# Kernel optimization log

Measured on AMD Instinct MI355X. Metric: run time of the kernel, lower is better.

Reference implementation:

```python
"""Hybrid streaming-encoder trunk: DEPTH layers of parallel head groups (Hymba style).

Each layer is one mixer sub-layer:
  h = RMSNorm(x);  p = h @ W_in (one combined projection, columns split among groups)
  x <- x + W_out @ concat_g[ silu(gate_g) * mixer_g(p_g) ]
Five head groups of width GROUP_WIDTH (=256) each, mixing width D_MIX = 1280:
  A forgetting attention (FoX), B stick-breaking attention, C HGRN2 gated linear
  recurrence, D multi-scale causal pooling, E cross-attention into memory tokens.
Inputs:  x (BATCH, SEQ, D_MODEL), mem (BATCH, N_MEM, D_MODEL), per-layer parameters
         stacked on a leading DEPTH axis.
Output:  (BATCH, SEQ, D_MODEL).
"""
import jax
import jax.numpy as jnp
from jax import lax
import numpy as np

D_MODEL = 1024
BATCH = 32
SEQ = 2048
DEPTH = 2

CHUNK = 64
N_MEM = 256
GROUP_WIDTH = D_MODEL // 4
N_GROUPS = 5
D_MIX = N_GROUPS * GROUP_WIDTH
N_HEADS = 4
HEAD_DIM = GROUP_WIDTH // N_HEADS
POOL_WINDOWS = (2, 4, 8, 16)
POOL_CH = GROUP_WIDTH // len(POOL_WINDOWS)
Q_BLOCK = 128
EPS = 1e-6
NEG_BIG = -1e30
LB_FLOOR = 1e-30
IN_SPLITS = (GROUP_WIDTH,) * 4 + (N_HEADS,) + (GROUP_WIDTH,) * 12
D_IN = sum(IN_SPLITS)


F32 = jnp.float32


def _rms(x, g):
    xf = x.astype(F32)
    y = xf * lax.rsqrt(jnp.mean(xf * xf, axis=-1, keepdims=True) + EPS)
    return (y * g.astype(F32)).astype(x.dtype)


def _split_heads(t):
    b, s, _ = t.shape
    return t.reshape(b, s, N_HEADS, HEAD_DIM).transpose(0, 2, 1, 3)


def _merge_heads(t):
    b, h, s, d = t.shape
    return t.transpose(0, 2, 1, 3).reshape(b, s, h * d)


def _forgetting_attention(q, k, v, log_f):
    s_len = q.shape[2]
    c = jnp.cumsum(log_f, axis=-1)
    scale = HEAD_DIM ** -0.5
    outs = []
    for i in range(s_len // Q_BLOCK):
        t0, t1 = i * Q_BLOCK, (i + 1) * Q_BLOCK
        logits = jnp.einsum('bhtd,bhsd->bhts', q[:, :, t0:t1], k[:, :, :t1]).astype(F32) * scale
        logits = logits + c[:, :, t0:t1, None] - c[:, :, None, :t1]
        mask = jnp.arange(t1)[None, :] <= jnp.arange(t0, t1)[:, None]
        probs = jax.nn.softmax(jnp.where(mask, logits, NEG_BIG), axis=-1)
        outs.append(jnp.einsum('bhts,bhsd->bhtd', probs.astype(v.dtype), v[:, :, :t1]))
    return jnp.concatenate(outs, axis=2)


def _stick_breaking_attention(q, k, v):
    s_len = q.shape[2]
    scale = HEAD_DIM ** -0.5
    outs = []
    for i in range(s_len // Q_BLOCK):
        t0, t1 = i * Q_BLOCK, (i + 1) * Q_BLOCK
        z = jnp.einsum('bhtd,bhsd->bhts', q[:, :, t0:t1], k[:, :, :t1]).astype(F32) * scale
        mask = jnp.arange(t1)[None, :] < jnp.arange(t0, t1)[:, None]
        log_one_minus = jnp.where(mask, jax.nn.log_sigmoid(-z), 0.0)
        log_between = lax.cumsum(log_one_minus, axis=3, reverse=True) - log_one_minus
        log_w = jnp.where(mask, jax.nn.log_sigmoid(z) + log_between, NEG_BIG)
        weights = jnp.where(mask, jnp.exp(log_w), 0.0)
        outs.append(jnp.einsum('bhts,bhsd->bhtd', weights.astype(v.dtype), v[:, :, :t1]))
    return jnp.concatenate(outs, axis=2)


def _hgrn2(q, k, v, log_f):
    b, h, s_len, dk = q.shape
    dv = v.shape[-1]
    n_chunks = s_len // CHUNK

    def chunks(t):
        return t.astype(F32).reshape(b, h, n_chunks, CHUNK, t.shape[-1]).transpose(2, 0, 1, 3, 4)

    causal = jnp.tril(jnp.ones((CHUNK, CHUNK), dtype=bool))[:, :, None]

    def step(state, inp):
        qc, kc, vc, gc = inp
        bcum = jnp.cumsum(gc, axis=2)
        o_inter = jnp.einsum('bhtd,bhde->bhte', qc * jnp.exp(bcum), state)
        diff = bcum[:, :, :, None, :] - bcum[:, :, None, :, :]
        decay = jnp.where(causal, jnp.exp(jnp.where(causal, diff, 0.0)), 0.0)
        scores = jnp.einsum('bhtd,bhsd,bhtsd->bhts', qc, kc, decay)
        o_intra = jnp.einsum('bhts,bhse->bhte', scores, vc)
        b_last = bcum[:, :, -1, :]
        state = jnp.exp(b_last)[..., None] * state + jnp.einsum(
            'bhsd,bhse->bhde', kc * jnp.exp(b_last[:, :, None, :] - bcum), vc)
        return state, o_inter + o_intra

    state0 = jnp.zeros((b, h, dk, dv), F32)
    _, o = lax.scan(step, state0, (chunks(q), chunks(k), chunks(v), chunks(log_f)))
    return o.transpose(1, 2, 0, 3, 4).reshape(b, h, s_len, dv)


def _pool_mixer(u, w, scale):
    b, s_len, _ = u.shape
    n_g = len(POOL_WINDOWS)
    uf = u.astype(F32).reshape(b, s_len, n_g, POOL_CH)
    cs = jnp.cumsum(uf, axis=1)
    cs = jnp.concatenate([jnp.zeros_like(cs[:, :1]), cs], axis=1)
    pos = jnp.arange(1, s_len + 1, dtype=F32)
    means = []
    for gi, win in enumerate(POOL_WINDOWS):
        c = cs[:, :, gi]
        hi = c[:, 1:]
        lo = jnp.pad(c[:, :s_len + 1 - win], ((0, 0), (win - 1, 0), (0, 0)))
        means.append((hi - lo) / jnp.minimum(pos, win)[None, :, None])
    pooled = jnp.stack(means, axis=2)
    y = jnp.einsum('bsgc,gcd->bsgd', pooled - uf, w.astype(F32))
    y = y * scale.astype(F32).reshape(n_g, POOL_CH)
    return y.reshape(b, s_len, GROUP_WIDTH)


def _memory_attention(q, mem, mem_norm_g, mem_w_kv, q_norm, k_norm):
    mn = _rms(mem, mem_norm_g)
    kv = jnp.einsum('bmd,dn->bmn', mn, mem_w_kv)
    k, v = jnp.split(kv, 2, axis=-1)
    qh = _rms(_split_heads(q), q_norm)
    kh = _rms(_split_heads(k), k_norm)
    vh = _split_heads(v)
    logits = jnp.einsum('bhtd,bhmd->bhtm', qh, kh).astype(F32) * (HEAD_DIM ** -0.5)
    probs = jax.nn.softmax(logits, axis=-1)
    return _merge_heads(jnp.einsum('bhtm,bhmd->bhtd', probs.astype(vh.dtype), vh))


def _hybrid_layer(x, mem, norm_g, w_in, fox_f_bias, fox_q_norm, fox_k_norm, lower_bound,
                  hgrn_out_norm, pool_w, pool_scale, mem_norm_g, mem_w_kv, mem_q_norm,
                  mem_k_norm, w_out):
    h = _rms(x, norm_g)
    proj = jnp.einsum('bsd,dn->bsn', h, w_in)
    split_points = np.cumsum(IN_SPLITS)[:-1].tolist()
    (fq, fk, fv, fg, ff, sq, sk, sv, sg, hq, hf, hi, hg, pv, pg, mq, mg) = jnp.split(
        proj, split_points, axis=-1)

    log_f_fox = jax.nn.log_sigmoid((ff + fox_f_bias).astype(F32)).transpose(0, 2, 1)
    qa = _rms(_split_heads(fq), fox_q_norm)
    ka = _rms(_split_heads(fk), fox_k_norm)
    out_a = _merge_heads(_forgetting_attention(qa, ka, _split_heads(fv), log_f_fox))

    out_b = _merge_heads(_stick_breaking_attention(_split_heads(sq), _split_heads(sk), _split_heads(sv)))

    lb = lower_bound.astype(F32)
    hf32 = hf.astype(F32)
    log_lb = jnp.log(jnp.maximum(lb, LB_FLOOR))
    log_f_h = jnp.logaddexp(log_lb, jnp.log1p(-lb) + jax.nn.log_sigmoid(hf32))
    k_h = (1.0 - lb) * jax.nn.sigmoid(-hf32)
    oc = _hgrn2(_split_heads(jax.nn.silu(hq)), _split_heads(k_h), _split_heads(hi), _split_heads(log_f_h))
    oc = _rms(oc, hgrn_out_norm.reshape(N_HEADS, 1, HEAD_DIM))
    out_c = _merge_heads(oc)

    out_d = _pool_mixer(pv, pool_w, pool_scale)

    out_e = _memory_attention(mq, mem, mem_norm_g, mem_w_kv, mem_q_norm, mem_k_norm)

    mixed = jnp.concatenate([
        out_a.astype(x.dtype) * jax.nn.silu(fg),
        out_b.astype(x.dtype) * jax.nn.silu(sg),
        out_c.astype(x.dtype) * jax.nn.silu(hg),
        out_d.astype(x.dtype) * jax.nn.silu(pg),
        out_e.astype(x.dtype) * jax.nn.silu(mg),
    ], axis=-1)
    return x + jnp.einsum('bsn,nd->bsd', mixed, w_out).astype(x.dtype)


def setup_inputs(seed: int = 0) -> dict:
    key = jax.random.key(seed)
    ks = jax.random.split(key, 16)

    def nrm(k, shape, scale):
        return scale * jax.random.normal(k, shape, F32)

    return {
        "x": nrm(ks[0], (BATCH, SEQ, D_MODEL), 1.0),
        "mem": nrm(ks[1], (BATCH, N_MEM, D_MODEL), 1.0),
        "norm_g": 1.0 + nrm(ks[2], (DEPTH, D_MODEL), 0.02),
        "w_in": nrm(ks[3], (DEPTH, D_MODEL, D_IN), D_MODEL ** -0.5),
        "fox_f_bias": nrm(ks[4], (DEPTH, N_HEADS), 0.1),
        "fox_q_norm": 1.0 + nrm(ks[5], (DEPTH, HEAD_DIM), 0.02),
        "fox_k_norm": 1.0 + nrm(ks[6], (DEPTH, HEAD_DIM), 0.02),
        "hgrn_lb_logits": nrm(ks[7], (DEPTH, GROUP_WIDTH), 0.5),
        "hgrn_out_norm": 1.0 + nrm(ks[8], (DEPTH, GROUP_WIDTH), 0.02),
        "pool_w": nrm(ks[9], (DEPTH, len(POOL_WINDOWS), POOL_CH, POOL_CH), POOL_CH ** -0.5),
        "pool_scale": 1.0 + nrm(ks[10], (DEPTH, GROUP_WIDTH), 0.1),
        "mem_norm_g": 1.0 + nrm(ks[11], (DEPTH, D_MODEL), 0.02),
        "mem_w_kv": nrm(ks[12], (DEPTH, D_MODEL, 2 * GROUP_WIDTH), D_MODEL ** -0.5),
        "mem_q_norm": 1.0 + nrm(ks[13], (DEPTH, HEAD_DIM), 0.02),
        "mem_k_norm": 1.0 + nrm(ks[14], (DEPTH, HEAD_DIM), 0.02),
        "w_out": nrm(ks[15], (DEPTH, D_MIX, D_MODEL), D_MIX ** -0.5),
    }


def reference(x, mem, norm_g, w_in, fox_f_bias, fox_q_norm, fox_k_norm, hgrn_lb_logits,
              hgrn_out_norm, pool_w, pool_scale, mem_norm_g, mem_w_kv, mem_q_norm,
              mem_k_norm, w_out):
    p = jax.nn.softmax(hgrn_lb_logits.astype(F32), axis=0)
    lower_bounds = jnp.clip(jnp.cumsum(p, axis=0) - p[0:1], 0.0, 1.0 - 1e-6)
    for l in range(DEPTH):
        x = _hybrid_layer(x, mem, norm_g[l], w_in[l], fox_f_bias[l], fox_q_norm[l], fox_k_norm[l],
                          lower_bounds[l], hgrn_out_norm[l], pool_w[l], pool_scale[l],
                          mem_norm_g[l], mem_w_kv[l], mem_q_norm[l], mem_k_norm[l], w_out[l])
    return x
```

## Files before the change

kernel.hip:

```cpp
#include <hip/hip_runtime.h>
#include <hip/hip_cooperative_groups.h>
#include <cstdio>
#include <cstdint>
namespace cg = cooperative_groups;
namespace pg8 {
#define PG8_LAS __attribute__((address_space(3)))
typedef unsigned short bf16_t;
typedef short bf16x8 __attribute__((ext_vector_type(8)));
typedef float f32x4 __attribute__((ext_vector_type(4)));
typedef unsigned u32x4 __attribute__((ext_vector_type(4)));
constexpr int BM = 256, BK = 64, HALF = 128, HTB = HALF * BK * 2  , STAGE_BYTES = 8 * HTB, NXCD = 8, WGM = 8;

__host__ __device__ __forceinline__ int lds_byte(int r, int c) { const int st = (r >> 4) * 2 + (c >> 5), rr = r & 15, cc = c & 31, ob = rr * 64 + cc * 2; return st * 1024 + (ob ^ (((ob >> 9) & 1) << 5)); }
__host__ __device__ __forceinline__ void stage_rc(int b, int& R, int& C) { const int st = b / 1024, sb = b % 1024, swz = sb ^ (((sb >> 9) & 1) << 5); R = (st >> 1) * 16 + swz / 64; C = (st & 1) * 32 + (swz % 64) / 2; }
__host__ __device__ __forceinline__ int perm32(int rho) { const int n = rho >> 4, i = rho & 15; return 8 * (i >> 2) + 4 * n + (i & 3); }

struct Unit { int pm, pn; };
struct Gemm { const bf16_t* A; const bf16_t* Bt; int M, N, K; };

struct StaticOrder {
    int nM, nN, nwg, G, c;
    __host__ __device__ void init(int M, int N, int G_, int c_) { nM = M / BM; nN = N / BM; nwg = nM * nN; G = G_; c = c_; }
    __host__ __device__ bool next(int i, Unit& u) const {
        const long L = (long)i * G + c; if (L >= nwg) return false;
        int wgid = (int)L; { const int q = nwg / NXCD, r = nwg % NXCD, xcd = wgid % NXCD, off = wgid / NXCD; wgid = (xcd < r ? xcd * (q + 1) : r * (q + 1) + (xcd - r) * q) + off; }
        const int nig = WGM * nN, gid = wgid / nig, fm = gid * WGM, gsz = (nM - fm) < WGM ? (nM - fm) : WGM;
        u.pm = fm + ((wgid % nig) % gsz); u.pn = (wgid % nig) / gsz; return true;
    }
    __device__ __forceinline__ void a_ready(const Unit&) const {}
    __device__ __forceinline__ void done(const Unit&) const {}
};

__device__ __forceinline__ unsigned cvt_pk_bf16(float lo, float hi) { unsigned r; asm volatile("v_cvt_pk_bf16_f32 %0, %1, %2" : "=v"(r) : "v"(lo), "v"(hi)); return r; }
typedef float f32x2 __attribute__((ext_vector_type(2)));
__device__ __forceinline__ f32x2 gelu_pk(f32x2 v) {
    const f32x2 av = __builtin_elementwise_abs(v), d = av * 0.2316418882f + 1.0f;
    f32x2 t; t.x = __builtin_amdgcn_rcpf(d.x); t.y = __builtin_amdgcn_rcpf(d.y);
    f32x2 q = t * 0.5307027145f + (-0.7265760135f); q = q * t + 0.7107068705f; q = q * t + (-0.142248368f); q = q * t + 0.127414796f; q = q * t;
    const f32x2 s = (v * v) * (-0.72134752044f);
    f32x2 e; e.x = __builtin_amdgcn_exp2f(s.x); e.y = __builtin_amdgcn_exp2f(s.y);
    const f32x2 m = v * (q * e), r = v - m;
    f32x2 o; o.x = v.x < 0.f ? m.x : r.x; o.y = v.y < 0.f ? m.y : r.y; return o;
}

template <int ACT  > struct EpiBf16 {
    static constexpr bool PERM = true, AFTER_DRAIN = false; static_assert(ACT == 0 || ACT == 1, "EpiBf16: ACT is 0 (none) or 1 (gelu_pk)");
    bf16_t* O; int ldc; const float* bias; int split_cols; size_t split_stride; float scale0;
    __device__ __forceinline__ void operator()(const f32x4 (&acc)[2][2][4][2], const Unit& u, int wr, int wc, int fr, int fq) const {
        const int row0 = u.pm * BM + wr * 64 + fr; int colt = u.pn * BM; bf16_t* base = O;
        float sc = 1.f; if (split_cols) { const int t = colt / split_cols; base += (size_t)t * split_stride; colt -= t * split_cols; if (t == 0) sc = scale0; }
        const int col0 = colt + wc * 32 + 8 * fq, bcol0 = u.pn * BM + wc * 32 + 8 * fq;
        f32x4 bv[2][2];
#pragma unroll
        for (int bj = 0; bj < 2; ++bj)
#pragma unroll
            for (int n = 0; n < 2; ++n) bv[bj][n] = bias ? *(const f32x4*)(bias + bcol0 + bj * HALF + 4 * n) : (f32x4){0.f, 0.f, 0.f, 0.f};
#pragma unroll
        for (int ai = 0; ai < 2; ++ai)
#pragma unroll
            for (int m = 0; m < 4; ++m) { bf16_t* rowp = base + (size_t)(row0 + ai * HALF + m * 16) * ldc + col0;
#pragma unroll
                for (int bj = 0; bj < 2; ++bj) { f32x4 v0 = acc[ai][bj][m][0] + bv[bj][0], v1 = acc[ai][bj][m][1] + bv[bj][1];
                    if (ACT == 1) { f32x2 a = gelu_pk((f32x2){v0[0], v0[1]}), b = gelu_pk((f32x2){v0[2], v0[3]}), c = gelu_pk((f32x2){v1[0], v1[1]}), d = gelu_pk((f32x2){v1[2], v1[3]});
                        v0 = (f32x4){a.x, a.y, b.x, b.y}; v1 = (f32x4){c.x, c.y, d.x, d.y}; }
                    v0 = v0 * sc; v1 = v1 * sc; u32x4 w; w.x = cvt_pk_bf16(v0[0], v0[1]); w.y = cvt_pk_bf16(v0[2], v0[3]); w.z = cvt_pk_bf16(v1[0], v1[1]); w.w = cvt_pk_bf16(v1[2], v1[3]);
                    *(u32x4*)(rowp + bj * HALF) = w; } }
    }
};

struct EpiRes {
    static constexpr bool PERM = false, AFTER_DRAIN = false;
    const float* base; float* out; int ldc;
    __device__ __forceinline__ void operator()(const f32x4 (&acc)[2][2][4][2], const Unit& u, int wr, int wc, int fr, int fq) const {
        const int col0 = u.pn * BM + wc * 32 + 4 * fq;
#pragma unroll
        for (int ai = 0; ai < 2; ++ai)
#pragma unroll
            for (int m = 0; m < 4; ++m) { const size_t off = (size_t)(u.pm * BM + ai * HALF + wr * 64 + m * 16 + fr) * ldc + col0;
#pragma unroll
                for (int bj = 0; bj < 2; ++bj)
#pragma unroll
                    for (int n = 0; n < 2; ++n) { const f32x4 bs = *(const f32x4*)(base + off + bj * HALF + n * 16); *(f32x4*)(out + off + bj * HALF + n * 16) = bs + acc[ai][bj][m][n]; } }
    }
};

struct EpiResStats {
    static constexpr bool PERM = false, AFTER_DRAIN = false;
    const float* base; float* out; int ldc; unsigned short* xb; const float* gw  ; float* ssp  ; float* ffp  ;
    __device__ __forceinline__ void operator()(const f32x4 (&acc)[2][2][4][2], const Unit& u, int wr, int wc, int fr, int fq) const {
        const int col0 = u.pn * BM + wc * 32 + 4 * fq;
#pragma unroll
        for (int ai = 0; ai < 2; ++ai) {
            float ss[4]; f32x4 ff[4];
#pragma unroll
            for (int m = 0; m < 4; ++m) { ss[m] = 0.f; ff[m] = (f32x4){0.f, 0.f, 0.f, 0.f}; }
#pragma unroll
            for (int bj = 0; bj < 2; ++bj)
#pragma unroll
                for (int n = 0; n < 2; ++n) {
                    const int c = col0 + bj * HALF + n * 16;
                    const f32x4 g0 = *(const f32x4*)(gw + 4 * (size_t)c), g1 = *(const f32x4*)(gw + 4 * (size_t)c + 4), g2 = *(const f32x4*)(gw + 4 * (size_t)c + 8), g3 = *(const f32x4*)(gw + 4 * (size_t)c + 12);
#pragma unroll
                    for (int m = 0; m < 4; ++m) { const size_t off = (size_t)(u.pm * BM + ai * HALF + wr * 64 + m * 16 + fr) * ldc + c;
                        const f32x4 o = *(const f32x4*)(base + off) + acc[ai][bj][m][n];
                        *(f32x4*)(out + off) = o;
                        typedef unsigned u32x2_ __attribute__((ext_vector_type(2)));
                        *(u32x2_*)(xb + off) = (u32x2_){cvt_pk_bf16(o[0], o[1]), cvt_pk_bf16(o[2], o[3])};
                        ss[m] += (o[0] * o[0] + o[1] * o[1]) + (o[2] * o[2] + o[3] * o[3]);
                        ff[m] += g0 * o[0] + g1 * o[1] + g2 * o[2] + g3 * o[3]; }
                }
#pragma unroll
            for (int m = 0; m < 4; ++m) {
                float v5[5] = {ss[m], ff[m][0], ff[m][1], ff[m][2], ff[m][3]};
#pragma unroll
                for (int q = 0; q < 5; ++q) { auto a_ = __builtin_amdgcn_permlane16_swap(__float_as_uint(v5[q]), __float_as_uint(v5[q]), false, false); const float s_ = __uint_as_float(a_[0]) + __uint_as_float(a_[1]);
                    auto b_ = __builtin_amdgcn_permlane32_swap(__float_as_uint(s_), __float_as_uint(s_), false, false); v5[q] = __uint_as_float(b_[0]) + __uint_as_float(b_[1]); }
                if (fq == 0) { const size_t row = (size_t)(u.pm * BM + ai * HALF + wr * 64 + m * 16 + fr); const int slot = u.pn * 4 + wc;
                    ssp[row * 16 + slot] = v5[0]; *(f32x4*)(ffp + (row * 16 + slot) * 4) = (f32x4){v5[1], v5[2], v5[3], v5[4]}; }
            }
            asm volatile("" ::: "memory");
        }
    }
};
struct EpiBf16RowScale {
    static constexpr bool PERM = true, AFTER_DRAIN = false;
    bf16_t* O; int ldc; const float* ssp; float inv_k, eps;
    __device__ __forceinline__ void operator()(const f32x4 (&acc)[2][2][4][2], const Unit& u, int wr, int wc, int fr, int fq) const {
        const int row0 = u.pm * BM + wr * 64 + fr; const int col0 = u.pn * BM + wc * 32 + 8 * fq;
#pragma unroll
        for (int ai = 0; ai < 2; ++ai)
#pragma unroll
            for (int m = 0; m < 4; ++m) { const size_t row = (size_t)(row0 + ai * HALF + m * 16);
                const f32x4 a = *(const f32x4*)(ssp + row * 16), b = *(const f32x4*)(ssp + row * 16 + 4), c = *(const f32x4*)(ssp + row * 16 + 8), d = *(const f32x4*)(ssp + row * 16 + 12);
                const float tot = ((a[0] + a[1]) + (a[2] + a[3])) + ((b[0] + b[1]) + (b[2] + b[3])) + ((c[0] + c[1]) + (c[2] + c[3])) + ((d[0] + d[1]) + (d[2] + d[3]));
                const float sc = 1.0f / sqrtf(tot * inv_k + eps);
                bf16_t* rowp = O + row * ldc + col0;
#pragma unroll
                for (int bj = 0; bj < 2; ++bj) { const f32x4 v0 = acc[ai][bj][m][0] * sc, v1 = acc[ai][bj][m][1] * sc;
                    u32x4 w; w.x = cvt_pk_bf16(v0[0], v0[1]); w.y = cvt_pk_bf16(v0[2], v0[3]); w.z = cvt_pk_bf16(v1[0], v1[1]); w.w = cvt_pk_bf16(v1[2], v1[3]);
                    *(u32x4*)(rowp + bj * HALF) = w; } }
    }
};
template <class Epi, class Sched, bool ALIGN_EPI = false, bool SP2 = false>
__device__ __forceinline__ void gemm_phase(PG8_LAS unsigned char* lds, const Gemm g, const Sched& S, const Epi& E) {
    const int tid = threadIdx.x, wid = __builtin_amdgcn_readfirstlane(tid >> 6), lane = tid & 63, wr = wid >> 2, wc = wid & 3, fr = lane & 15, fq = lane >> 4;
    const int K = g.K, nt = K / BK;
    unsigned voffA[2], voffB[2];
#pragma unroll
    for (int i = 0; i < 2; ++i) { int R, C; stage_rc(tid * 16 + i * 8192, R, C); const int Rb = Epi::PERM ? ((R & ~31) + perm32(R & 31)) : R;
        voffA[i] = (unsigned)(R * K + C) * 2u; voffB[i] = (unsigned)(Rb * K + C) * 2u; }
    const size_t kstep = (size_t)(BK * 2);
    const size_t hstep = (size_t)HALF * K * 2;
    const size_t tstep = 2 * hstep;
    const unsigned ldsw = (unsigned)wid * 1024u;
    const int aoff = lds_byte(wr * 64 + fr, fq * 8), boff = lds_byte(wc * 32 + fr, fq * 8);
#define PG8_SA(b, h) (((b) * 2 + (h)) * HTB)
#define PG8_SB(b, h) ((4 + (b) * 2 + (h)) * HTB)
#define PG8_STAGE(bufoff, gbase, voff) do { _Pragma("unroll") for (int _i = 0; _i < 2; ++_i) \
        __builtin_amdgcn_global_load_lds((const unsigned*)((const char*)(gbase) + (voff)[_i]), (PG8_LAS unsigned*)(lds + (bufoff) + ldsw + _i * 8192), 16, 0, 0); } while (0)
#define PG8_LDA(dst, b, h) do { _Pragma("unroll") for (int m = 0; m < 4; ++m) _Pragma("unroll") for (int k = 0; k < 2; ++k) dst[m][k] = *(const PG8_LAS bf16x8*)(lds + PG8_SA(b, h) + aoff + m * 2048 + k * 1024); } while (0)
#define PG8_LDB(dst, b, h) do { _Pragma("unroll") for (int n = 0; n < 2; ++n) _Pragma("unroll") for (int k = 0; k < 2; ++k) dst[n][k] = *(const PG8_LAS bf16x8*)(lds + PG8_SB(b, h) + boff + n * 2048 + k * 1024); } while (0)
#define PG8_MMA(ai, bj, At, Bt) do { __builtin_amdgcn_s_setprio(1); _Pragma("unroll") for (int m = 0; m < 4; ++m) _Pragma("unroll") for (int n = 0; n < 2; ++n) _Pragma("unroll") for (int k = 0; k < 2; ++k) \
        acc[ai][bj][m][n] = __builtin_amdgcn_mfma_f32_16x16x32_bf16(Bt[n][k], At[m][k], acc[ai][bj][m][n], 0, 0, 0); __builtin_amdgcn_s_setprio(0); } while (0)
#define PG8_WAIT_V(n) asm volatile("s_waitcnt vmcnt(" #n ")" ::: "memory")
#define PG8_WAIT_L(n) asm volatile("s_waitcnt lgkmcnt(" #n ")" ::: "memory")
#define PG8_BAR __builtin_amdgcn_s_barrier()
#define PG8_SCHED __builtin_amdgcn_sched_barrier(0)
    Unit cur, nxt; int ui = 0;
    if (!S.next(0, cur)) return;
    f32x4 acc[2][2][4][2];
#pragma unroll
    for (int a = 0; a < 2; ++a)
#pragma unroll
        for (int b = 0; b < 2; ++b)
#pragma unroll
            for (int m = 0; m < 4; ++m)
#pragma unroll
                for (int n = 0; n < 2; ++n) acc[a][b][m][n] = (f32x4){0.f, 0.f, 0.f, 0.f};
    bf16x8 At[4][2], B0[2][2], B1[2][2];
    const char* cA = (const char*)g.A + (size_t)cur.pm * tstep; const char* cB = (const char*)g.Bt + (size_t)cur.pn * tstep;
    S.a_ready(cur);
    if constexpr (SP2) {
        PG8_STAGE(PG8_SB(0, 0), cB, voffB); PG8_STAGE(PG8_SB(0, 1), cB + hstep, voffB); PG8_STAGE(PG8_SA(0, 0), cA, voffA); PG8_STAGE(PG8_SA(0, 1), cA + hstep, voffA);
        if (wr == 1) PG8_BAR;
        PG8_WAIT_V(2); PG8_BAR;
        PG8_STAGE(PG8_SB(1, 0), cB + kstep, voffB); PG8_STAGE(PG8_SA(1, 0), cA + kstep, voffA); PG8_STAGE(PG8_SB(1, 1), cB + hstep + kstep, voffB);
        PG8_WAIT_V(6); PG8_BAR;
    } else {
        PG8_STAGE(PG8_SB(0, 0), cB, voffB); PG8_STAGE(PG8_SA(0, 0), cA, voffA); PG8_STAGE(PG8_SB(0, 1), cB + hstep, voffB); PG8_STAGE(PG8_SA(0, 1), cA + hstep, voffA);
        if (wr == 1) PG8_BAR;
        PG8_WAIT_V(4); PG8_BAR;
        PG8_STAGE(PG8_SB(1, 0), cB + kstep, voffB); PG8_STAGE(PG8_SA(1, 0), cA + kstep, voffA); PG8_STAGE(PG8_SB(1, 1), cB + hstep + kstep, voffB);
        PG8_WAIT_V(6); PG8_BAR;
    }
    for (;;) {
        const bool has_next = S.next(ui + 1, nxt);
        const char* nA = has_next ? (const char*)g.A + (size_t)nxt.pm * tstep : cA; const char* nB = has_next ? (const char*)g.Bt + (size_t)nxt.pn * tstep : cB;
        for (int t = 0; t < nt; t += 2) {
            const bool last = (t == nt - 2);
            const char* a1 = cA + (size_t)(t + 1) * kstep;
            const char* a2 = last ? nA : cA + (size_t)(t + 2) * kstep; const char* b2 = last ? nB : cB + (size_t)(t + 2) * kstep;
            const char* a3 = a2 + kstep; const char* b3 = b2 + kstep;
            if (last && has_next) S.a_ready(nxt);
            if constexpr (SP2) {
            PG8_LDB(B0, 0, 0); PG8_LDB(B1, 0, 1); PG8_SCHED; PG8_LDA(At, 0, 0); PG8_STAGE(PG8_SA(1, 1), a1 + hstep, voffA);
            PG8_WAIT_V(8); PG8_WAIT_L(0); PG8_BAR; PG8_MMA(0, 0, At, B0); PG8_MMA(0, 1, At, B1); PG8_BAR; PG8_SCHED;
            PG8_LDA(At, 0, 1); PG8_STAGE(PG8_SB(0, 0), b2, voffB); PG8_STAGE(PG8_SB(0, 1), b2 + hstep, voffB); PG8_STAGE(PG8_SA(0, 0), a2, voffA);
            PG8_WAIT_V(8); PG8_WAIT_L(0); PG8_BAR; PG8_MMA(1, 0, At, B0); PG8_MMA(1, 1, At, B1); PG8_BAR; PG8_SCHED;
            PG8_LDB(B0, 1, 0); PG8_LDB(B1, 1, 1); PG8_SCHED; PG8_LDA(At, 1, 0); PG8_STAGE(PG8_SA(0, 1), a2 + hstep, voffA);
            PG8_WAIT_V(8); PG8_WAIT_L(0); PG8_BAR; PG8_MMA(0, 0, At, B0); PG8_MMA(0, 1, At, B1); PG8_BAR; PG8_SCHED;
            PG8_LDA(At, 1, 1); PG8_STAGE(PG8_SB(1, 0), b3, voffB); PG8_STAGE(PG8_SB(1, 1), b3 + hstep, voffB); PG8_STAGE(PG8_SA(1, 0), a3, voffA);
            PG8_WAIT_V(8); PG8_WAIT_L(0); PG8_BAR; PG8_MMA(1, 0, At, B0); PG8_MMA(1, 1, At, B1); PG8_BAR; PG8_SCHED;
            } else {
            PG8_LDB(B0, 0, 0); PG8_SCHED; PG8_LDA(At, 0, 0); PG8_STAGE(PG8_SA(1, 1), a1 + hstep, voffA);
            PG8_WAIT_L(8); PG8_BAR; PG8_WAIT_L(0); PG8_MMA(0, 0, At, B0); PG8_BAR; PG8_SCHED;
            PG8_LDB(B1, 0, 1); PG8_STAGE(PG8_SB(0, 0), b2, voffB);
            PG8_BAR; PG8_WAIT_L(0); PG8_MMA(0, 1, At, B1); PG8_BAR;
            PG8_LDA(At, 0, 1); PG8_STAGE(PG8_SA(0, 0), a2, voffA);
            PG8_BAR; PG8_WAIT_L(0); PG8_MMA(1, 0, At, B0); PG8_BAR; PG8_SCHED;
            PG8_STAGE(PG8_SB(0, 1), b2 + hstep, voffB);
            PG8_WAIT_V(6); PG8_BAR; PG8_MMA(1, 1, At, B1); PG8_BAR;
            PG8_LDB(B0, 1, 0); PG8_SCHED; PG8_LDA(At, 1, 0); PG8_STAGE(PG8_SA(0, 1), a2 + hstep, voffA);
            PG8_WAIT_L(8); PG8_BAR; PG8_WAIT_L(0); PG8_MMA(0, 0, At, B0); PG8_BAR; PG8_SCHED;
            PG8_LDB(B1, 1, 1); PG8_STAGE(PG8_SB(1, 0), b3, voffB);
            PG8_BAR; PG8_WAIT_L(0); PG8_MMA(0, 1, At, B1); PG8_BAR;
            PG8_LDA(At, 1, 1); PG8_STAGE(PG8_SA(1, 0), a3, voffA);
            PG8_BAR; PG8_WAIT_L(0); PG8_MMA(1, 0, At, B0); PG8_BAR; PG8_SCHED;
            PG8_STAGE(PG8_SB(1, 1), b3 + hstep, voffB);
            PG8_WAIT_V(6); PG8_BAR; PG8_MMA(1, 1, At, B1); PG8_BAR;
            }
        }
        if constexpr (ALIGN_EPI) { if (wr == 0) PG8_BAR; }
        if constexpr (!Epi::AFTER_DRAIN) { E(acc, cur, wr, wc, fr, fq); S.done(cur); }
        if (!has_next) break;
#pragma unroll
        for (int a = 0; a < 2; ++a)
#pragma unroll
            for (int b = 0; b < 2; ++b)
#pragma unroll
                for (int m = 0; m < 4; ++m)
#pragma unroll
                    for (int n = 0; n < 2; ++n) acc[a][b][m][n] = (f32x4){0.f, 0.f, 0.f, 0.f};
        cur = nxt; cA = nA; cB = nB; ++ui;
        if constexpr (ALIGN_EPI) { if (wr == 1) PG8_BAR; }
    }
    PG8_WAIT_V(0);
    if constexpr (!ALIGN_EPI) { if (wr == 0) PG8_BAR; }
    PG8_BAR;
    if constexpr (Epi::AFTER_DRAIN) { E.fused(acc, cur, wr, wc, fr, fq, lds, wid, lane); S.done(cur); }
#undef PG8_SA
#undef PG8_SB
#undef PG8_STAGE
#undef PG8_LDA
#undef PG8_LDB
#undef PG8_MMA
#undef PG8_WAIT_V
#undef PG8_WAIT_L
#undef PG8_BAR
#undef PG8_SCHED
}
}
#ifndef EPI_NORM
#define EPI_NORM 0
#endif

#ifndef PROBE_PH
#define PROBE_PH 0
#endif
#ifndef PROBE_UNIT
#define PROBE_UNIT 0
#endif
#ifndef PROBE_SUB
#define PROBE_SUB 0
#endif
#ifndef MK_SINGLE_LAUNCH
#define MK_SINGLE_LAUNCH 1
#endif

constexpr int DM = 1024, NB = 32, SEQ = 2048, NTOK = NB * SEQ, NMEM = 256, DIN = 4100, NP = 4096, DMIX = 1280, NH = 4, HD = 64, DEPTH = 2;
constexpr float EPS = 1e-6f, LOG2E = 1.4426950408889634f;
constexpr int C_FQ = 0, C_FK = 256, C_FV = 512, C_FG = 768, C_SQ = 1024, C_SK = 1280, C_SV = 1536, C_SG = 1792, C_HQ = 2048, C_HF = 2304, C_HI = 2560, C_HG = 2816, C_PV = 3072, C_PG = 3328, C_MQ = 3584, C_MG = 3840;
constexpr int O_FOX = 0, O_SB = 256, O_HG = 512, O_POOL = 768, O_MEM = 1024;

constexpr size_t MiB = 1u << 20;
constexpr size_t WS_CTL = 0, CTL_ZERO_BYTES = 32768;
constexpr size_t WS_WIN = 2 * MiB, WIN_BYTES = (size_t)NP * DM * 2;
constexpr size_t WS_WOUT = 18 * MiB, WOUT_BYTES = (size_t)DM * DMIX * 2;
constexpr size_t WS_WKV = 24 * MiB, WKV_BYTES = (size_t)512 * DM * 2;
constexpr size_t WS_WPOOL = 27 * MiB, WPOOL_BYTES = 4 * 64 * 64 * 2;
constexpr size_t WS_LF = 26 * MiB;
constexpr size_t WS_MNB = 28 * MiB, MNB_BYTES = (size_t)NB * NMEM * DM * 2;
constexpr size_t WS_KVM = 60 * MiB, KVM_BYTES = (size_t)NB * NMEM * 512 * 2;
constexpr size_t WS_HB = 76 * MiB;
constexpr size_t WS_MIX = 204 * MiB;
constexpr size_t WS_PROJ = 364 * MiB;
constexpr size_t WS_C2 = 876 * MiB;
constexpr size_t WS_SSP = 877 * MiB;
constexpr size_t WS_FFP = 881 * MiB;
constexpr size_t WS_GW = 897 * MiB;
constexpr size_t WS_END = 898 * MiB;

constexpr int LDS_BYTES = 147456;
constexpr int LDS_SLOT = LDS_BYTES - 64;

#define LAS __attribute__((address_space(3)))
typedef LAS unsigned char* ldsp;
typedef unsigned short bf16_t;
typedef short bf16x8 __attribute__((ext_vector_type(8)));
typedef short s16x4 __attribute__((ext_vector_type(4)));
typedef float f32x16 __attribute__((ext_vector_type(16)));
typedef float f32x4 __attribute__((ext_vector_type(4)));
typedef float f32x2 __attribute__((ext_vector_type(2)));
typedef unsigned u32x4 __attribute__((ext_vector_type(4)));
typedef unsigned u32x2 __attribute__((ext_vector_type(2)));
typedef __bf16 bf16x2_t __attribute__((ext_vector_type(2)));

#define DI __device__ __forceinline__
DI float bf_lo(unsigned u) { return __uint_as_float(u << 16); }
DI float bf_hi(unsigned u) { return __uint_as_float(u & 0xffff0000u); }
DI unsigned pk2(float lo, float hi) { f32x2 v = {lo, hi}; bf16x2_t b = __builtin_convertvector(v, bf16x2_t); return __builtin_bit_cast(unsigned, b); }
DI float ex2(float x) { return __builtin_amdgcn_exp2f(x); }
DI float rcpf_(float x) { return __builtin_amdgcn_rcpf(x); }
DI float silu_f(float x) { return x * rcpf_(1.f + ex2(-x * LOG2E)); }
template <int CTRL> DI float dppf(float v) { return __uint_as_float((unsigned)__builtin_amdgcn_update_dpp(0, (int)__float_as_uint(v), CTRL, 0xF, 0xF, true)); }
DI float sum8(float v) { v += dppf<0xB1>(v); v += dppf<0x4E>(v); v += dppf<0x141>(v); return v; }
DI float sum16(float v) { v = sum8(v); v += dppf<0x140>(v); return v; }
DI float wave_sum(float v) { v = sum16(v);
    return (__int_as_float(__builtin_amdgcn_readlane(__float_as_int(v), 0)) + __int_as_float(__builtin_amdgcn_readlane(__float_as_int(v), 16))) +
           (__int_as_float(__builtin_amdgcn_readlane(__float_as_int(v), 32)) + __int_as_float(__builtin_amdgcn_readlane(__float_as_int(v), 48))); }
DI void halves(float x, float& lo, float& hi) { auto rr = __builtin_amdgcn_permlane32_swap(__float_as_uint(x), __float_as_uint(x), false, false); lo = __uint_as_float(rr[0]); hi = __uint_as_float(rr[1]); }
template <class T> DI T* launder(T* p) { asm volatile("" : "+s"(p)); return p; }
#define MFMA32(a, b, c) __builtin_amdgcn_mfma_f32_32x32x16_bf16((a), (b), (c), 0, 0, 0)

struct Params {
    const float *x, *mem, *norm_g, *w_in, *fox_f_bias, *fox_q_norm, *fox_k_norm, *lb_logits, *hgrn_out_norm, *pool_w, *pool_scale, *mem_norm_g, *mem_w_kv, *mem_q_norm, *mem_k_norm, *w_out;
    float* out; unsigned char* ws; int ph_lo, ph_hi;
};
typedef const __attribute__((address_space(4))) Params* kargp;
DI kargp kargs() { kargp p = (kargp)__builtin_amdgcn_kernarg_segment_ptr(); asm volatile("" : "+s"(p)); return p; }

DI void transpose_item(const float* W, int K, int ldw, bf16_t* WT, int k0, int src_n0, int dst_n0, LAS float* scr, int lane, const float* kscale = nullptr) {
#pragma unroll 8
    for (int i = 0; i < 32; ++i) { const int kk = 2 * i + (lane >> 5); scr[kk * 33 + (lane & 31)] = W[(size_t)(k0 + kk) * ldw + src_n0 + (lane & 31)] * (kscale ? kscale[k0 + kk] : 1.f); }
    asm volatile("s_waitcnt lgkmcnt(0)" ::: "memory");
    const int c = lane & 7;
#pragma unroll
    for (int j = 0; j < 4; ++j) { const int n = (lane >> 3) + 8 * j; const LAS float* s = scr + (8 * c) * 33 + n;
        u32x4 o; o.x = pk2(s[0 * 33], s[1 * 33]); o.y = pk2(s[2 * 33], s[3 * 33]); o.z = pk2(s[4 * 33], s[5 * 33]); o.w = pk2(s[6 * 33], s[7 * 33]);
        *(u32x4*)(WT + (size_t)(dst_n0 + n) * K + k0 + 8 * c) = o; }
    asm volatile("s_waitcnt lgkmcnt(0)" ::: "memory");
}

DI void weights_phase(ldsp lds, int gw, int NGW, int wave, int lane) {
    if (EPI_NORM) { kargp P = kargs(); float* gwt = (float*)(P->ws + WS_GW);
      for (int i = gw * 64 + lane; i < DM * 4; i += NGW * 64) { const int c = i >> 2, j = i & 3; gwt[i] = P->norm_g[DM + c] * P->w_in[(size_t)DM * DIN + (size_t)c * DIN + 1024 + j]; } }
    { kargp P = kargs(); const float* pw = P->pool_w; bf16_t* wt = (bf16_t*)(P->ws + WS_WPOOL);
      for (int i = gw * 64 + lane; i < DEPTH * 4 * 64 * 64; i += NGW * 64) { const int lg = i >> 12, c = (i >> 6) & 63, d = i & 63; wt[(lg * 64 + d) * 64 + c] = (bf16_t)(pk2(pw[i], 0.f) & 0xffffu); } }
    LAS float* scr = (LAS float*)(lds + wave * 16384);
    constexpr int I_IN = (DM / 64) * (NP / 32), I_OUT = (DMIX / 64) * (DM / 32), I_KV = (DM / 64) * (512 / 32), I_L = I_IN + I_OUT + I_KV;
    for (int it = gw; it < DEPTH * I_L; it += NGW) {
        const int l = it / I_L; int r = it % I_L; kargp P = kargs();
        if (r < I_IN) { const int nblk = NP / 32, kb = r / nblk, nb = r % nblk, n0 = 32 * nb;
            transpose_item(P->w_in + (size_t)l * DM * DIN, DM, DIN, (bf16_t*)(P->ws + WS_WIN + l * WIN_BYTES), 64 * kb, n0 + (n0 >= 1024 ? 4 : 0), n0, scr, lane, (EPI_NORM && l == 1) ? P->norm_g + DM : nullptr); continue; }
        r -= I_IN;
        if (r < I_OUT) { const int nblk = DM / 32, kb = r / nblk, nb = r % nblk;
            transpose_item(P->w_out + (size_t)l * DMIX * DM, DMIX, DM, (bf16_t*)(P->ws + WS_WOUT + l * WOUT_BYTES), 64 * kb, 32 * nb, 32 * nb, scr, lane); continue; }
        r -= I_OUT;
        { const int nblk = 512 / 32, kb = r / nblk, nb = r % nblk;
            transpose_item(P->mem_w_kv + (size_t)l * DM * 512, DM, 512, (bf16_t*)(P->ws + WS_WKV + l * WKV_BYTES), 64 * kb, 32 * nb, 32 * nb, scr, lane); }
    }
}

DI void memnorm_phase(int gw, int NGW, int lane) {
    kargp P = kargs(); const float* mng = P->mem_norm_g; const float* memp = P->mem; unsigned char* ws = P->ws;
    f32x4 g0[4], g1[4];
#pragma unroll
    for (int j = 0; j < 4; ++j) { g0[j] = ((const f32x4*)mng)[64 * j + lane]; g1[j] = ((const f32x4*)(mng + DM))[64 * j + lane]; }
    for (int m = gw; m < NB * NMEM; m += NGW) {
        const f32x4* xr = (const f32x4*)(memp + (size_t)m * DM) + lane;
        f32x4 v[4]; float s = 0.f;
#pragma unroll
        for (int j = 0; j < 4; ++j) { v[j] = xr[64 * j]; s += (v[j].x * v[j].x + v[j].y * v[j].y) + (v[j].z * v[j].z + v[j].w * v[j].w); }
        const float rstd = 1.0f / sqrtf(wave_sum(s) * (1.f / DM) + EPS);
        u32x2* o0 = (u32x2*)(ws + WS_MNB + (size_t)m * DM * 2) + lane; u32x2* o1 = (u32x2*)(ws + WS_MNB + MNB_BYTES + (size_t)m * DM * 2) + lane;
#pragma unroll
        for (int j = 0; j < 4; ++j) { const f32x4 y = v[j] * rstd; const f32x4 a = y * g0[j], b = y * g1[j];
            o0[64 * j] = (u32x2){pk2(a.x, a.y), pk2(a.z, a.w)}; o1[64 * j] = (u32x2){pk2(b.x, b.y), pk2(b.z, b.w)}; }
    }
}

DI void norm_phase(ldsp lds, const float* x, const float* g, const float* w_in_l, const float* fbias, bf16_t* hb, float* lf, int gw, int NGW, int mend, int tid, int lane) {
    for (int k = tid; k < DM; k += 512) { const int j = k >> 8, ln = (k & 255) >> 2, i = k & 3;
        *(LAS f32x4*)(lds + 16 * ((j * 4 + i) * 64 + ln)) = *(const f32x4*)(w_in_l + (size_t)k * DIN + 1024); }
    __syncthreads();
    f32x4 gv[4];
#pragma unroll
    for (int j = 0; j < 4; ++j) gv[j] = ((const f32x4*)g)[64 * j + lane];
    const float mybias = fbias[lane & 3];
    f32x4 nv[4], nv2[4];
    if (gw < mend) { const f32x4* xr = (const f32x4*)(x + (size_t)gw * DM) + lane;
#pragma unroll
        for (int j = 0; j < 4; ++j) nv[j] = xr[64 * j]; }
    if (gw + NGW < mend) { const f32x4* xr = (const f32x4*)(x + (size_t)(gw + NGW) * DM) + lane;
#pragma unroll
        for (int j = 0; j < 4; ++j) nv2[j] = xr[64 * j]; }
    for (int m = gw; m < mend; m += NGW) {
        f32x4 v[4]; float s = 0.f;
#pragma unroll
        for (int j = 0; j < 4; ++j) { v[j] = nv[j]; nv[j] = nv2[j]; }
        if (m + 2 * NGW < mend) { const f32x4* xn = (const f32x4*)(x + (size_t)(m + 2 * NGW) * DM) + lane;
#pragma unroll
            for (int j = 0; j < 4; ++j) nv2[j] = xn[64 * j]; }
#pragma unroll
        for (int j = 0; j < 4; ++j) s += (v[j].x * v[j].x + v[j].y * v[j].y) + (v[j].z * v[j].z + v[j].w * v[j].w);
        const float rstd = 1.0f / sqrtf(wave_sum(s) * (1.f / DM) + EPS);
        u32x2* o8 = (u32x2*)(hb + (size_t)m * DM) + lane;
        f32x4 ff = {0.f, 0.f, 0.f, 0.f};
#pragma unroll
        for (int j = 0; j < 4; ++j) { const f32x4 y = (v[j] * rstd) * gv[j];
            o8[64 * j] = (u32x2){pk2(y.x, y.y), pk2(y.z, y.w)};
#pragma unroll
            for (int i = 0; i < 4; ++i) { const f32x4 w = *(LAS f32x4*)(lds + 16 * ((j * 4 + i) * 64 + lane)); ff += w * y[i]; } }
        ff.x = wave_sum(ff.x); ff.y = wave_sum(ff.y); ff.z = wave_sum(ff.z); ff.w = wave_sum(ff.w);
        if (lane < 4) { const float z = (lane == 0 ? ff.x : lane == 1 ? ff.y : lane == 2 ? ff.z : ff.w) + mybias;
            lf[(size_t)m * 4 + lane] = fminf(z, 0.f) - log1pf(expf(-fabsf(z))); }
    }
    __syncthreads();
}

DI void knorm_rows(bf16_t* base, int nrows4  , int stride, const float* kw, int gw, int NGW, int lane) {
    const f32x4 w0 = *(const f32x4*)(kw + 8 * (lane & 7)), w1 = *(const f32x4*)(kw + 8 * (lane & 7) + 4);
    for (int r8 = gw; r8 < nrows4 / 8; r8 += NGW) { const int rid = r8 * 8 + (lane >> 3);
        u32x4* p = (u32x4*)(base + (size_t)(rid >> 2) * stride + (rid & 3) * HD + 8 * (lane & 7));
        const u32x4 kr = *p;
        const float f[8] = {bf_lo(kr.x), bf_hi(kr.x), bf_lo(kr.y), bf_hi(kr.y), bf_lo(kr.z), bf_hi(kr.z), bf_lo(kr.w), bf_hi(kr.w)};
        float ss = 0.f;
#pragma unroll
        for (int j = 0; j < 8; ++j) ss += f[j] * f[j];
        ss = sum8(ss);
        const float rstd = __builtin_amdgcn_rsqf(ss * (1.f / HD) + EPS);
        *p = (u32x4){pk2(f[0] * rstd * w0.x, f[1] * rstd * w0.y), pk2(f[2] * rstd * w0.z, f[3] * rstd * w0.w), pk2(f[4] * rstd * w1.x, f[5] * rstd * w1.y), pk2(f[6] * rstd * w1.z, f[7] * rstd * w1.w)}; }
}
DI void kprep_phase(ldsp lds, int layer) {
    kargp P = kargs(); const int tid = threadIdx.x, lane = tid & 63, wave = __builtin_amdgcn_readfirstlane(tid >> 6), gw = blockIdx.x * 8 + wave, NGW = gridDim.x * 8;
    knorm_rows((bf16_t*)(P->ws + WS_PROJ) + C_FK, NTOK * 4, NP, P->fox_k_norm + layer * HD, gw, NGW, lane);
    knorm_rows((bf16_t*)(P->ws + WS_KVM + layer * KVM_BYTES), NB * NMEM * 4, 512, P->mem_k_norm + layer * HD, gw, NGW, lane);
    if (blockIdx.x < NB * NH) {
        const int b = blockIdx.x >> 2, h = blockIdx.x & 3;
        const float* lfp = (const float*)(P->ws + WS_LF) + (size_t)b * SEQ * 4 + h;
        float a[4];
#pragma unroll
        for (int j = 0; j < 4; ++j) a[j] = lfp[(size_t)(4 * tid + j) * 4];
        const float s0 = a[0], s1 = s0 + a[1], s2 = s1 + a[2], s3 = s2 + a[3];
        float inc = s3;
#pragma unroll
        for (int off = 1; off < 64; off <<= 1) { const float v = __shfl_up(inc, off); if (lane >= off) inc += v; }
        LAS float* wsum = (LAS float*)lds;
        if (lane == 63) wsum[wave] = inc;
        __syncthreads();
        float offs = 0.f;
        for (int w = 0; w < wave; ++w) offs += wsum[w];
        const float pre = offs + inc - s3;
        *(f32x4*)((float*)(P->ws + WS_C2) + (size_t)blockIdx.x * SEQ + 4 * tid) = (f32x4){(pre + s0) * LOG2E, (pre + s1) * LOG2E, (pre + s2) * LOG2E, (pre + s3) * LOG2E};
        __syncthreads();
    }
}

constexpr int ATT_SLOT = 16384, ATT_NSLOT = 5, ATT_NRES = 6, ATT_CS = ATT_NRES * ATT_SLOT, ATT_FLAG = ATT_CS + 8192, ATT_RK = ATT_FLAG + 128, ATT_WT = ATT_RK + ATT_NRES * 256, ATT_Q = ATT_WT + 64, ATT_END = ATT_Q + 32768;
static_assert(ATT_END <= 147392, "attention LDS map");
#ifndef FUSE_NORM
#define FUSE_NORM 0
#endif
#ifndef ATT_STAGGER
#define ATT_STAGGER 0
#endif
#ifndef ATT_TILE_SKIP
#define ATT_TILE_SKIP 1
#endif
DI int crow(int reg, int h) { return (reg & 3) + 8 * (reg >> 2) + 4 * h; }
DI int swz8(int row) { const int x = (row >> 1) & 7; return ((x & 1) << 2) | (x >> 1); }
DI u32x4 pack8(const f32x16& p, int s) { return (u32x4){pk2(p[8 * s], p[8 * s + 1]), pk2(p[8 * s + 2], p[8 * s + 3]), pk2(p[8 * s + 4], p[8 * s + 5]), pk2(p[8 * s + 6], p[8 * s + 7])}; }
DI s16x4 tr_rd(ldsp p) { typedef short v4i16_t __attribute__((ext_vector_type(4))); return __builtin_bit_cast(s16x4, __builtin_amdgcn_ds_read_tr16_b64_v4i16((LAS v4i16_t*)p)); }
DI void att_zero(f32x16& p0, f32x16& p1) {
#pragma unroll
    for (int i = 0; i < 16; ++i) { p0[i] = 0.f; p1[i] = 0.f; }
}
template <int MODE> DI void att_bias(f32x16& p0, f32x16& p1, ldsp lds, int slot, int kt, int hh) {
    if (MODE == 1) return;
#pragma unroll
    for (int g = 0; g < 4; ++g) {
        const f32x4 r0 = *(LAS f32x4*)(lds + ATT_RK + 4 * (64 * slot + 8 * g + 4 * hh)), r1 = *(LAS f32x4*)(lds + ATT_RK + 4 * (64 * slot + 32 + 8 * g + 4 * hh));
        if (MODE == 0) { const f32x4 c0 = *(LAS f32x4*)(lds + ATT_CS + 4 * (64 * kt + 8 * g + 4 * hh)), c1 = *(LAS f32x4*)(lds + ATT_CS + 4 * (64 * kt + 32 + 8 * g + 4 * hh));
#pragma unroll
            for (int j = 0; j < 4; ++j) { p0[4 * g + j] = p0[4 * g + j] * r0[j] + c0[j]; p1[4 * g + j] = p1[4 * g + j] * r1[j] + c1[j]; } }
        else {
#pragma unroll
            for (int j = 0; j < 4; ++j) { p0[4 * g + j] *= r0[j]; p1[4 * g + j] *= r1[j]; } }
    }
}
template <int MODE> DI void att_prep(ldsp lds, int slot, int kt, const float* lfp, int tid, int lane, int wid) {
    if (MODE == 1) return;
    { const int row = tid >> 3, sc = tid & 7;
      const u32x4 kr = *(LAS u32x4*)(lds + slot * ATT_SLOT + row * 128 + ((sc ^ swz8(row)) << 4));
      const float f[8] = {bf_lo(kr.x), bf_hi(kr.x), bf_lo(kr.y), bf_hi(kr.y), bf_lo(kr.z), bf_hi(kr.z), bf_lo(kr.w), bf_hi(kr.w)};
      float ss = 0.f;
#pragma unroll
      for (int j = 0; j < 8; ++j) ss += f[j] * f[j];
      ss = sum8(ss);
      if (sc == 0) *(LAS float*)(lds + ATT_RK + 4 * (64 * slot + row)) = __builtin_amdgcn_rsqf(ss * (1.f / HD) + EPS); }
    if (MODE == 0 && wid == 0) {
        const float a = lfp[(size_t)(64 * kt + lane) * 4] * LOG2E;
        float suf = a;
#pragma unroll
        for (int off = 1; off < 64; off <<= 1) { const float v = __shfl_down(suf, off); if (lane + off < 64) suf += v; }
        const float E = *(LAS float*)(lds + ATT_WT + 32);
        *(LAS float*)(lds + ATT_CS + 4 * (64 * kt + lane)) = E + suf - a;
        if (lane == 0) *(LAS float*)(lds + ATT_WT + 32) = E + suf;
    }
}
DI void att_qk(f32x16& p0, f32x16& p1, ldsp Kb, ldsp Qb  , int r, int hh) {
    const int sw = swz8(r);
#pragma unroll
    for (int ks = 0; ks < 4; ++ks) {
        const int co = ((2 * ks + hh) ^ sw) << 4;
        const bf16x8 k0 = *(LAS bf16x8*)(Kb + r * 128 + co);
        const bf16x8 k1 = *(LAS bf16x8*)(Kb + (32 + r) * 128 + co);
        const bf16x8 qv = *(LAS bf16x8*)(Qb + 1024 * ks);
        p0 = MFMA32(k0, qv, p0); p1 = MFMA32(k1, qv, p1); }
}
DI void att_pv(f32x16& o0, f32x16& o1, ldsp Vb, const f32x16& p0, const f32x16& p1, int hh, int q4, int p4, int blk) {
    const int rl = 4 * hh + q4, sl = swz8(rl), sh = swz8(rl + 8), cb = 2 * blk + (p4 >> 1), in8 = 8 * (p4 & 1);
    const int ol0 = rl * 128 + ((cb ^ sl) << 4) + in8, ol1 = rl * 128 + (((4 + cb) ^ sl) << 4) + in8;
    const int oh0 = (rl + 8) * 128 + ((cb ^ sh) << 4) + in8, oh1 = (rl + 8) * 128 + (((4 + cb) ^ sh) << 4) + in8;
#pragma unroll
    for (int sb = 0; sb < 2; ++sb)
#pragma unroll
        for (int s = 0; s < 2; ++s) {
            const bf16x8 pf = __builtin_bit_cast(bf16x8, pack8(sb ? p1 : p0, s));
            ldsp a = Vb + (32 * sb + 16 * s) * 128;
            const s16x4 l0 = tr_rd(a + ol0), h0 = tr_rd(a + oh0), l1 = tr_rd(a + ol1), h1 = tr_rd(a + oh1);
            const bf16x8 v0 = __builtin_shufflevector(l0, h0, 0, 1, 2, 3, 4, 5, 6, 7), v1 = __builtin_shufflevector(l1, h1, 0, 1, 2, 3, 4, 5, 6, 7);
            o0 = MFMA32(v0, pf, o0); o1 = MFMA32(v1, pf, o1);
        }
}
DI void att_softmax(f32x16& p0, f32x16& p1, float& m_run, float& l_run, f32x16& o0, f32x16& o1) {
    float tm = fmaxf(p0[0], p1[0]);
#pragma unroll
    for (int i = 1; i < 16; ++i) tm = fmaxf(tm, fmaxf(p0[i], p1[i]));
    { float lo_, hi_; halves(tm, lo_, hi_); tm = fmaxf(lo_, hi_); }
    const float mn = fmaxf(m_run, tm);
    if (__any(mn > m_run)) { const float alpha = ex2(m_run - mn); l_run *= alpha;
#pragma unroll
        for (int i = 0; i < 16; ++i) { o0[i] *= alpha; o1[i] *= alpha; } }
    m_run = mn;
    float rs = 0.f;
#pragma unroll
    for (int i = 0; i < 16; ++i) { p0[i] = ex2(p0[i] - mn); p1[i] = ex2(p1[i] - mn); rs += p0[i] + p1[i]; }
    l_run += rs;
}
DI float mul_s(float a, float b) { return a * b; }
template <bool BAND> DI void att_sb(f32x16& p0, f32x16& p1, float& R, int jrel, int qrel, int hh) {
#pragma unroll
    for (int sb = 1; sb >= 0; --sb) {
#pragma unroll
        for (int g = 3; g >= 0; --g) {
            float omb[4], be[4];
#pragma unroll
            for (int j = 0; j < 4; ++j) { const float z = sb ? p1[4 * g + j] : p0[4 * g + j];
                float e = ex2(z);
                if (BAND) { const int kv = 64 * jrel + 32 * sb + 8 * g + 4 * hh + j; if (kv >= qrel) e = 0.f; }
                omb[j] = rcpf_(1.f + e); be[j] = 1.f - omb[j]; }
            const float t2 = omb[3], t1 = mul_s(t2, omb[2]), t0 = mul_s(t1, omb[1]), my4 = mul_s(t0, omb[0]);
            float lo_, hi_; halves(my4, lo_, hi_);
            const float base = hh ? R : mul_s(R, hi_);
            const float w3 = mul_s(be[3], base), w2 = mul_s(be[2], mul_s(base, t2)), w1 = mul_s(be[1], mul_s(base, t1)), w0 = mul_s(be[0], mul_s(base, t0));
            R = mul_s(R, mul_s(lo_, hi_));
            if (sb) { p1[4 * g] = w0; p1[4 * g + 1] = w1; p1[4 * g + 2] = w2; p1[4 * g + 3] = w3; }
            else { p0[4 * g] = w0; p0[4 * g + 1] = w1; p0[4 * g + 2] = w2; p0[4 * g + 3] = w3; }
// ... 651 lines not shown
```

Measured before the change: 2.229 ms.

## Restructure residual-stats epilogue per row and use fast math intrinsics in norm phases

The residual-stats epilogue now reduces one row at a time instead of holding accumulators for four rows, which lowers register pressure. It also reloads the gate weights inside the loop rather than hoisting them. The RMS-norm phases replace 1/sqrtf with the hardware rsq intrinsic, and the norm phase uses nontemporal loads for x. The log-sigmoid is rewritten with hardware exp2/log intrinsics. Together these aim to cut register spills and instruction cost, at the risk of slight precision differences and extra redundant gate-weight loads.

New measurement: 2.213 ms. Within noise of the previous version (-0.7%).

```diff
diff --git a/kernel.hip b/kernel.hip
--- a/kernel.hip
+++ b/kernel.hip
@@ -90,36 +90,29 @@
     __device__ __forceinline__ void operator()(const f32x4 (&acc)[2][2][4][2], const Unit& u, int wr, int wc, int fr, int fq) const {
         const int col0 = u.pn * BM + wc * 32 + 4 * fq;
 #pragma unroll
-        for (int ai = 0; ai < 2; ++ai) {
-            float ss[4]; f32x4 ff[4];
-#pragma unroll
-            for (int m = 0; m < 4; ++m) { ss[m] = 0.f; ff[m] = (f32x4){0.f, 0.f, 0.f, 0.f}; }
-#pragma unroll
-            for (int bj = 0; bj < 2; ++bj)
-#pragma unroll
-                for (int n = 0; n < 2; ++n) {
-                    const int c = col0 + bj * HALF + n * 16;
-                    const f32x4 g0 = *(const f32x4*)(gw + 4 * (size_t)c), g1 = *(const f32x4*)(gw + 4 * (size_t)c + 4), g2 = *(const f32x4*)(gw + 4 * (size_t)c + 8), g3 = *(const f32x4*)(gw + 4 * (size_t)c + 12);
-#pragma unroll
-                    for (int m = 0; m < 4; ++m) { const size_t off = (size_t)(u.pm * BM + ai * HALF + wr * 64 + m * 16 + fr) * ldc + c;
+        for (int ai = 0; ai < 2; ++ai)
+#pragma unroll
+            for (int m = 0; m < 4; ++m) {
+                float ss = 0.f; f32x4 ff = {0.f, 0.f, 0.f, 0.f};
+                const size_t rbase = (size_t)(u.pm * BM + ai * HALF + wr * 64 + m * 16 + fr);
+#pragma unroll
+                for (int bj = 0; bj < 2; ++bj)
+#pragma unroll
+                    for (int n = 0; n < 2; ++n) {
+                        const int c = col0 + bj * HALF + n * 16; const size_t off = rbase * ldc + c;
                         const f32x4 o = *(const f32x4*)(base + off) + acc[ai][bj][m][n];
                         *(f32x4*)(out + off) = o;
                         typedef unsigned u32x2_ __attribute__((ext_vector_type(2)));
                         *(u32x2_*)(xb + off) = (u32x2_){cvt_pk_bf16(o[0], o[1]), cvt_pk_bf16(o[2], o[3])};
-                        ss[m] += (o[0] * o[0] + o[1] * o[1]) + (o[2] * o[2] + o[3] * o[3]);
-                        ff[m] += g0 * o[0] + g1 * o[1] + g2 * o[2] + g3 * o[3]; }
-                }
-#pragma unroll
-            for (int m = 0; m < 4; ++m) {
-                float v5[5] = {ss[m], ff[m][0], ff[m][1], ff[m][2], ff[m][3]};
+                        ss += (o[0] * o[0] + o[1] * o[1]) + (o[2] * o[2] + o[3] * o[3]);
+                        ff += *(const f32x4*)(gw + 4 * (size_t)c) * o[0] + *(const f32x4*)(gw + 4 * (size_t)c + 4) * o[1] + *(const f32x4*)(gw + 4 * (size_t)c + 8) * o[2] + *(const f32x4*)(gw + 4 * (size_t)c + 12) * o[3]; }
+                float v5[5] = {ss, ff[0], ff[1], ff[2], ff[3]};
 #pragma unroll
                 for (int q = 0; q < 5; ++q) { auto a_ = __builtin_amdgcn_permlane16_swap(__float_as_uint(v5[q]), __float_as_uint(v5[q]), false, false); const float s_ = __uint_as_float(a_[0]) + __uint_as_float(a_[1]);
                     auto b_ = __builtin_amdgcn_permlane32_swap(__float_as_uint(s_), __float_as_uint(s_), false, false); v5[q] = __uint_as_float(b_[0]) + __uint_as_float(b_[1]); }
-                if (fq == 0) { const size_t row = (size_t)(u.pm * BM + ai * HALF + wr * 64 + m * 16 + fr); const int slot = u.pn * 4 + wc;
-                    ssp[row * 16 + slot] = v5[0]; *(f32x4*)(ffp + (row * 16 + slot) * 4) = (f32x4){v5[1], v5[2], v5[3], v5[4]}; }
+                if (fq == 0) { const int slot = u.pn * 4 + wc; ssp[rbase * 16 + slot] = v5[0]; *(f32x4*)(ffp + (rbase * 16 + slot) * 4) = (f32x4){v5[1], v5[2], v5[3], v5[4]}; }
+                asm volatile("" ::: "memory");
             }
-            asm volatile("" ::: "memory");
-        }
     }
 };
 struct EpiBf16RowScale {
@@ -381,7 +374,7 @@
         f32x4 v[4]; float s = 0.f;
 #pragma unroll
         for (int j = 0; j < 4; ++j) { v[j] = xr[64 * j]; s += (v[j].x * v[j].x + v[j].y * v[j].y) + (v[j].z * v[j].z + v[j].w * v[j].w); }
-        const float rstd = 1.0f / sqrtf(wave_sum(s) * (1.f / DM) + EPS);
+        const float rstd = __builtin_amdgcn_rsqf(wave_sum(s) * (1.f / DM) + EPS);
         u32x2* o0 = (u32x2*)(ws + WS_MNB + (size_t)m * DM * 2) + lane; u32x2* o1 = (u32x2*)(ws + WS_MNB + MNB_BYTES + (size_t)m * DM * 2) + lane;
 #pragma unroll
         for (int j = 0; j < 4; ++j) { const f32x4 y = v[j] * rstd; const f32x4 a = y * g0[j], b = y * g1[j];
@@ -400,20 +393,20 @@
     f32x4 nv[4], nv2[4];
     if (gw < mend) { const f32x4* xr = (const f32x4*)(x + (size_t)gw * DM) + lane;
 #pragma unroll
-        for (int j = 0; j < 4; ++j) nv[j] = xr[64 * j]; }
+        for (int j = 0; j < 4; ++j) nv[j] = __builtin_nontemporal_load(xr + 64 * j); }
     if (gw + NGW < mend) { const f32x4* xr = (const f32x4*)(x + (size_t)(gw + NGW) * DM) + lane;
 #pragma unroll
-        for (int j = 0; j < 4; ++j) nv2[j] = xr[64 * j]; }
+        for (int j = 0; j < 4; ++j) nv2[j] = __builtin_nontemporal_load(xr + 64 * j); }
     for (int m = gw; m < mend; m += NGW) {
         f32x4 v[4]; float s = 0.f;
 #pragma unroll
         for (int j = 0; j < 4; ++j) { v[j] = nv[j]; nv[j] = nv2[j]; }
         if (m + 2 * NGW < mend) { const f32x4* xn = (const f32x4*)(x + (size_t)(m + 2 * NGW) * DM) + lane;
 #pragma unroll
-            for (int j = 0; j < 4; ++j) nv2[j] = xn[64 * j]; }
+            for (int j = 0; j < 4; ++j) nv2[j] = __builtin_nontemporal_load(xn + 64 * j); }
 #pragma unroll
         for (int j = 0; j < 4; ++j) s += (v[j].x * v[j].x + v[j].y * v[j].y) + (v[j].z * v[j].z + v[j].w * v[j].w);
-        const float rstd = 1.0f / sqrtf(wave_sum(s) * (1.f / DM) + EPS);
+        const float rstd = __builtin_amdgcn_rsqf(wave_sum(s) * (1.f / DM) + EPS);
         u32x2* o8 = (u32x2*)(hb + (size_t)m * DM) + lane;
         f32x4 ff = {0.f, 0.f, 0.f, 0.f};
 #pragma unroll
@@ -423,7 +416,7 @@
             for (int i = 0; i < 4; ++i) { const f32x4 w = *(LAS f32x4*)(lds + 16 * ((j * 4 + i) * 64 + lane)); ff += w * y[i]; } }
         ff.x = wave_sum(ff.x); ff.y = wave_sum(ff.y); ff.z = wave_sum(ff.z); ff.w = wave_sum(ff.w);
         if (lane < 4) { const float z = (lane == 0 ? ff.x : lane == 1 ? ff.y : lane == 2 ? ff.z : ff.w) + mybias;
-            lf[(size_t)m * 4 + lane] = fminf(z, 0.f) - log1pf(expf(-fabsf(z))); }
+            lf[(size_t)m * 4 + lane] = fminf(z, 0.f) - 0.6931471805599453f * __builtin_amdgcn_logf(1.f + ex2(-fabsf(z) * LOG2E)); }
     }
     __syncthreads();
 }
```
